# Kernel tuning notes

Measured on AMD Instinct MI355X. Metric: run time of the kernel, lower is better.

Reference implementation:

```python
"""Hybrid bidirectional encoder layer with parallel head groups (Hymba-style).

Each layer applies one mixer sub-layer:
  h = RMSNorm(x)
  u = h @ W_in   (one combined projection; its columns are partitioned into
                  differential-attention q/k/v, dilated-attention q/k/v and a
                  SiLU gate path of the full mixing width)
  A = differential attention (4 heads, ALiBi, QK-norm, per-head sub-norm)
  B = LongNet-style dilated sliding-window attention (8 heads, patterns
      (128,1),(512,4),(2048,16) merged by softmax denominators, ALiBi, QK-norm)
  x = x + (concat[A, B] * silu(z)) @ W_out
  x = x + sigmoid(RMSNorm(x) @ W_pg) * (p[i] @ W_pp)   (per-layer input embedding)

Inputs:  x (BATCH, SEQ, D_MODEL), p (DEPTH, BATCH, SEQ, 256), per-layer weights
         stacked over DEPTH.
Output:  (BATCH, SEQ, D_MODEL)
"""
import math
import jax, jax.numpy as jnp
from jax import lax
import numpy as np

D_MODEL = 1024
BATCH = 2
SEQ = 8192
DEPTH = 1

PLE_DIM = 256
HEAD_DIM = 64
DIFF_HEADS = 4
DIFF_QK = 2 * HEAD_DIM
DIFF_V = 2 * HEAD_DIM
DIFF_WIDTH = DIFF_HEADS * DIFF_V
DIL_HEADS = 8
DIL_WIDTH = DIL_HEADS * HEAD_DIM
DIL_PATTERNS = ((128, 1), (512, 4), (2048, 16))
MIX_WIDTH = DIFF_WIDTH + DIL_WIDTH
Q_BLOCK = 128
NORM_EPS = 1e-6
MASK_VALUE = -1e30

IN_SPLIT_SIZES = (
    DIFF_HEADS * DIFF_QK,
    DIFF_HEADS * DIFF_QK,
    DIFF_WIDTH,
    DIL_WIDTH,
    DIL_WIDTH,
    DIL_WIDTH,
    MIX_WIDTH,
)
IN_WIDTH = sum(IN_SPLIT_SIZES)
IN_SPLIT_IDX = tuple(int(v) for v in np.cumsum(IN_SPLIT_SIZES)[:-1])


def rms_norm(t, g):
    tf = t.astype(jnp.float32)
    y = tf * lax.rsqrt(jnp.mean(tf * tf, axis=-1, keepdims=True) + NORM_EPS)
    return (y * g.astype(jnp.float32)).astype(t.dtype)


def alibi_slopes(n_heads):
    return jnp.exp2(-8.0 * jnp.arange(1, n_heads + 1, dtype=jnp.float32) / n_heads)


def diff_attention(q, k, v, lam, slopes):
    """q, k: (B,S,H,2,Dh) normalised; v: (B,S,H,2Dh). Returns (B,S,H,2Dh)."""
    B, S, H, _, Dh = q.shape
    scale = Dh ** -0.5
    nqb = S // Q_BLOCK
    pos = jnp.arange(S)
    qb = q.reshape(B, nqb, Q_BLOCK, H, 2, Dh).transpose(1, 0, 2, 3, 4, 5)
    qpos = pos.reshape(nqb, Q_BLOCK)

    def block(args):
        qblk, qp = args
        s = jnp.einsum('bqhce,bkhce->bchqk', qblk, k).astype(jnp.float32) * scale
        dist = jnp.abs(qp[:, None] - pos[None, :]).astype(jnp.float32)
        s = s - slopes[:, None, None] * dist
        a = jax.nn.softmax(s, axis=-1)
        w = a[:, 0] - lam * a[:, 1]
        return jnp.einsum('bhqk,bkhe->bqhe', w.astype(v.dtype), v)

    out = lax.map(block, (qb, qpos))
    return out.transpose(1, 0, 2, 3, 4).reshape(B, S, H, 2 * Dh)


def dilated_branch(q, k, v, slopes, window, dilation):
    """Bidirectional dilated window attention for one (window, dilation) pattern.

    Query t attends to t + j*dilation for j in [-r, r], r = window // (2*dilation).
    Positions are split into `dilation` residue classes; inside each class the
    pattern is a radius-r band, evaluated with banded blocks of size r.
    q, k, v: (B,S,H,Dh). Returns output (B,S,H,Dh) and log-sum-exp (B,S,H).
    """
    B, S, H, Dh = q.shape
    r = window // (2 * dilation)
    blk = r
    unit = dilation * blk
    Lp = -(-S // unit) * unit
    n = Lp // dilation
    nb = n // blk
    scale = Dh ** -0.5

    def split(t):
        t = jnp.pad(t, ((0, 0), (0, Lp - S), (0, 0), (0, 0)))
        return t.reshape(B, nb, blk, dilation, H, Dh)

    def window3(t):
        tp = jnp.pad(t, ((0, 0), (1, 1), (0, 0), (0, 0), (0, 0), (0, 0)))
        return jnp.concatenate([tp[:, :-2], tp[:, 1:-1], tp[:, 2:]], axis=2)

    qs = split(q)
    kw = window3(split(k))
    vw = window3(split(v))

    qi = jnp.arange(nb)[:, None] * blk + jnp.arange(blk)[None, :]
    kj = (jnp.arange(nb)[:, None] - 1) * blk + jnp.arange(3 * blk)[None, :]
    rel = qi[:, :, None] - kj[:, None, :]
    kpos = kj[:, :, None] * dilation + jnp.arange(dilation)[None, None, :]
    key_ok = ((kj >= 0)[:, :, None] & (kpos < S)).transpose(0, 2, 1)
    mask = (jnp.abs(rel) <= r)[:, None, None] & key_ok[:, :, None, None, :]
    dist = (dilation * jnp.abs(rel)).astype(jnp.float32)[:, None, None]
    bias = -slopes[:, None, None] * dist

    s = jnp.einsum('bnqche,bnkche->bnchqk', qs, kw).astype(jnp.float32) * scale + bias
    s = jnp.where(mask, s, MASK_VALUE)
    m = jnp.max(s, axis=-1, keepdims=True)
    e = jnp.exp(s - m)
    l = jnp.sum(e, axis=-1, keepdims=True)
    o = jnp.einsum('bnchqk,bnkche->bnqche', e.astype(v.dtype), vw)
    inv_l = (1.0 / l[..., 0]).transpose(0, 1, 4, 2, 3)[..., None]
    o = (o.astype(jnp.float32) * inv_l).reshape(B, Lp, H, Dh)[:, :S]
    lse = (m[..., 0] + jnp.log(l[..., 0])).transpose(0, 1, 4, 2, 3).reshape(B, Lp, H)[:, :S]
    return o, lse


def dilated_attention(q, k, v, slopes):
    """Mixture of dilation patterns merged by their softmax denominators."""
    outs, lses = [], []
    for window, dilation in DIL_PATTERNS:
        o, lse = dilated_branch(q, k, v, slopes, window, dilation)
        outs.append(o)
        lses.append(lse)
    w = jax.nn.softmax(jnp.stack(lses, axis=0), axis=0)
    out = jnp.sum(w[..., None] * jnp.stack(outs, axis=0), axis=0)
    return out.astype(q.dtype)


def setup_inputs(seed: int = 0) -> dict:
    key = jax.random.key(seed)
    ks = jax.random.split(key, 20)
    f32 = jnp.float32

    def gain(k, n):
        return 1.0 + 0.02 * jax.random.normal(k, (DEPTH, n), f32)

    return {
        "x": jax.random.normal(ks[0], (BATCH, SEQ, D_MODEL), f32),
        "p": jax.random.normal(ks[1], (DEPTH, BATCH, SEQ, PLE_DIM), f32),
        "mix_norm_g": gain(ks[2], D_MODEL),
        "w_in": jax.random.normal(ks[3], (DEPTH, D_MODEL, IN_WIDTH), f32) * D_MODEL ** -0.5,
        "diff_q_norm_g": gain(ks[4], HEAD_DIM),
        "diff_k_norm_g": gain(ks[5], HEAD_DIM),
        "lambda_q1": 0.1 * jax.random.normal(ks[6], (DEPTH, HEAD_DIM), f32),
        "lambda_k1": 0.1 * jax.random.normal(ks[7], (DEPTH, HEAD_DIM), f32),
        "lambda_q2": 0.1 * jax.random.normal(ks[8], (DEPTH, HEAD_DIM), f32),
        "lambda_k2": 0.1 * jax.random.normal(ks[9], (DEPTH, HEAD_DIM), f32),
        "diff_sub_norm_g": gain(ks[10], DIFF_V),
        "dil_q_norm_g": gain(ks[11], HEAD_DIM),
        "dil_k_norm_g": gain(ks[12], HEAD_DIM),
        "w_out": jax.random.normal(ks[13], (DEPTH, MIX_WIDTH, D_MODEL), f32) * MIX_WIDTH ** -0.5,
        "ple_norm_g": gain(ks[14], D_MODEL),
        "w_ple_gate": jax.random.normal(ks[15], (DEPTH, D_MODEL, D_MODEL), f32) * D_MODEL ** -0.5,
        "w_ple_proj": jax.random.normal(ks[16], (DEPTH, PLE_DIM, D_MODEL), f32) * PLE_DIM ** -0.5,
    }


def reference(x, p, mix_norm_g, w_in, diff_q_norm_g, diff_k_norm_g,
              lambda_q1, lambda_k1, lambda_q2, lambda_k2, diff_sub_norm_g,
              dil_q_norm_g, dil_k_norm_g, w_out, ple_norm_g, w_ple_gate, w_ple_proj):
    B, S, _ = x.shape
    diff_slopes = alibi_slopes(DIFF_HEADS)
    dil_slopes = alibi_slopes(DIL_HEADS)
    for i in range(DEPTH):
        lam_init = 0.8 - 0.6 * math.exp(-0.3 * i)
        h = rms_norm(x, mix_norm_g[i])
        u = h @ w_in[i]
        dq, dk, dv, bq, bk, bv, z = jnp.split(u, IN_SPLIT_IDX, axis=-1)

        dq = rms_norm(dq.reshape(B, S, DIFF_HEADS, 2, HEAD_DIM), diff_q_norm_g[i])
        dk = rms_norm(dk.reshape(B, S, DIFF_HEADS, 2, HEAD_DIM), diff_k_norm_g[i])
        dv = dv.reshape(B, S, DIFF_HEADS, DIFF_V)
        lam = (jnp.exp(jnp.sum(lambda_q1[i].astype(jnp.float32) * lambda_k1[i].astype(jnp.float32)))
               - jnp.exp(jnp.sum(lambda_q2[i].astype(jnp.float32) * lambda_k2[i].astype(jnp.float32)))
               + lam_init)
        a = diff_attention(dq, dk, dv, lam, diff_slopes)
        a = rms_norm(a, diff_sub_norm_g[i]) * (1.0 - lam_init)
        a = a.reshape(B, S, DIFF_WIDTH)

        bq = rms_norm(bq.reshape(B, S, DIL_HEADS, HEAD_DIM), dil_q_norm_g[i])
        bk = rms_norm(bk.reshape(B, S, DIL_HEADS, HEAD_DIM), dil_k_norm_g[i])
        bv = bv.reshape(B, S, DIL_HEADS, HEAD_DIM)
        b = dilated_attention(bq, bk, bv, dil_slopes).reshape(B, S, DIL_WIDTH)

        y = jnp.concatenate([a, b], axis=-1) * jax.nn.silu(z)
        x = x + y @ w_out[i]

        gate = jax.nn.sigmoid(rms_norm(x, ple_norm_g[i]) @ w_ple_gate[i])
        x = x + gate * (p[i] @ w_ple_proj[i])
    return x
```

## Files before the change

### kernel.hip

```cpp
#include <hip/hip_runtime.h>
#include <hip/hip_cooperative_groups.h>
#include <cstdio>
#include <cstdint>
namespace cg = cooperative_groups;
constexpr size_t MiB = 1u << 20;
constexpr size_t WS_CTL = 0, CTL_ZERO_BYTES = 32768, WS_GAINS = 65536, WS_SSQ = 1 * MiB;
constexpr size_t WS_WIN = 2 * MiB, WS_WOUT = 10 * MiB, WS_WPG = 12 * MiB, WS_WPP = 14 * MiB;
constexpr size_t WS_XN = 16 * MiB;
constexpr size_t WS_PB = 48 * MiB;
constexpr size_t WS_QD = 56 * MiB, WS_KD = 72 * MiB, WS_VD = 88 * MiB, WS_QB = 104 * MiB, WS_KB = 120 * MiB, WS_VB = 136 * MiB;
constexpr size_t WS_ZS = 184 * MiB;
constexpr size_t WS_PP = 216 * MiB, WS_END = 248 * MiB;
namespace pg8 {
#define PG8_LAS __attribute__((address_space(3)))
typedef unsigned short bf16_t;
typedef short bf16x8 __attribute__((ext_vector_type(8)));
typedef float f32x4 __attribute__((ext_vector_type(4)));
typedef unsigned u32x4 __attribute__((ext_vector_type(4)));
constexpr int BM = 256, BK = 64, HALF = 128, HTB = HALF * BK * 2  , STAGE_BYTES = 8 * HTB, NXCD = 8, WGM = 8;

__host__ __device__ __forceinline__ int lds_byte(int r, int c) { const int st = (r >> 4) * 2 + (c >> 5), rr = r & 15, cc = c & 31, ob = rr * 64 + cc * 2; return st * 1024 + (ob ^ (((ob >> 9) & 1) << 5)); }
__host__ __device__ __forceinline__ void stage_rc(int b, int& R, int& C) { const int st = b / 1024, sb = b % 1024, swz = sb ^ (((sb >> 9) & 1) << 5); R = (st >> 1) * 16 + swz / 64; C = (st & 1) * 32 + (swz % 64) / 2; }
__host__ __device__ __forceinline__ int perm32(int rho) { const int n = rho >> 4, i = rho & 15; return 8 * (i >> 2) + 4 * n + (i & 3); }

// ... 309 lines not shown
      for (int t = 0; t < 2; ++t)
#pragma unroll
          for (int dt = 0; dt < 4; ++dt) va[t][dt] = 16384 + 256 * (8 * hi + 4 * t + q) + 16 * (((dt ^ q) << 2) | ((2 * blk + (pp >> 1)) ^ ((2 * hi + t) & 3))) + 8 * (pp & 1); }
    f32x16 o[4];
#pragma unroll
    for (int i = 0; i < 4; ++i) o[i] = f32x16{};
    float l = 0.f;
#define MFMA32(a_, b_, c_) __builtin_amdgcn_mfma_f32_32x32x16_bf16(a_, b_, c_, 0, 0, 0)
#define KFRAG(st_, mt_, ks_) (*(const LAS3 bf16x8*)((st_) + kbase + (mt_) * 4096 + (((2 * (ks_) + hi) ^ kx) << 4)))
#define VFRAG(st_, dt_, kk_) cat8(vtr((st_) + va[0][dt_] + 4096 * (kk_)), vtr((st_) + va[1][dt_] + 4096 * (kk_)))
#define PB_EL(SC, mt_, r_) { const float v_ = __builtin_amdgcn_exp2f(SC[mt_][r_]); SC[mt_][r_] = v_; ls += v_; }
#define PA_EL(SN, mt_, r_) { const float d_ = qrel - (float)(32 * (mt_) + ((r_) & 7) + 16 * ((r_) >> 3)); SN[mt_][r_] = __builtin_fmaf(-slope2, __builtin_fabsf(d_), SN[mt_][r_]); }
#define PACK8(SC, mt_, s8_) __builtin_bit_cast(bf16x8, (u32x4){pkbf(SC[mt_][s8_], SC[mt_][s8_ + 1]), pkbf(SC[mt_][s8_ + 2], SC[mt_][s8_ + 3]), pkbf(SC[mt_][s8_ + 4], SC[mt_][s8_ + 5]), pkbf(SC[mt_][s8_ + 6], SC[mt_][s8_ + 7])})
#define BFR(v_) __uint_as_float(pkbf((v_), 0.f) << 16)
    bf16x8 kxf[2];
#pragma unroll
    for (int mt = 0; mt < 2; ++mt) { const float fj = (float)(32 * mt + krow); u32x4 w; w.x = pkbf(fj, fj); w.y = pkbf(1.0f, 1.0f); w.z = pkbf(1.0f, 0.f); w.w = 0u; if (hi) w = (u32x4){0u, 0u, 0u, 0u}; kxf[mt] = __builtin_bit_cast(bf16x8, w); }
    const float s1_ = BFR(slope2), s2_ = BFR(slope2 - s1_);
    const unsigned sc_pos = pkbf(s1_, s2_), sc_neg = pkbf(-s1_, -s2_);
#define MKQX(X_, w0_) ({ const float X__ = (X_); const float x1_ = BFR(X__); const float r1_ = X__ - x1_; const float x2_ = BFR(r1_); const float x3_ = r1_ - x2_; \
        u32x4 w_; w_.x = (w0_); w_.y = pkbf(x1_, x2_); w_.z = pkbf(x3_, 0.f); w_.w = 0u; if (hi) w_ = (u32x4){0u, 0u, 0u, 0u}; __builtin_bit_cast(bf16x8, w_); })
    f32x16 SA[2], SB_[2];
    { const int t0 = TILE_OF(0), t1 = TILE_OF(1);
      DMA_K(lds, t0); DMA_V(lds, t0);
      DMA_K(lds + STAGE_B, t1);
      DRAIN_BAR();
      asm volatile("" : "+v"(qf[0]), "+v"(qf[1]), "+v"(qf[2]), "+v"(qf[3]));
#pragma unroll
      for (int mt = 0; mt < 2; ++mt) { SA[mt] = f32x16{};
#pragma unroll
          for (int ks = 0; ks < 4; ++ks) SA[mt] = MFMA32(KFRAG(lds, mt, ks), qf[ks], SA[mt]); }
      const float qrel = (float)(qpos - 64 * t0 - 8 * hi);
#pragma unroll
      for (int mt = 0; mt < 2; ++mt)
#pragma unroll
          for (int r = 0; r < 16; ++r) PA_EL(SA, mt, r);
      asm volatile("s_waitcnt lgkmcnt(0)\n\ts_barrier" ::: "memory");
    }
#define SBAR() __builtin_amdgcn_sched_barrier(0)
#define STEP(SC, SN, i_, GEN, PAR) { const int i = (i_);        \
        LAS3 unsigned char* stc = lds + (PAR) * STAGE_B; LAS3 unsigned char* stn = lds + (1 - (PAR)) * STAGE_B; \
        const int t1 = TILE_OF(i + 1); \
        if (i + 2 < nt) { const int t2 = TILE_OF(i + 2); DMA_K(stc, t2); }        \
        DMA_V(stn, t1);                                                            \
        float ls = 0.f; bf16x8 pf[4]; bf16x8 vfA[4], vfB[4]; bf16x8 kf[8]; \
        _Pragma("unroll") for (int j = 0; j < 4; ++j) kf[j] = KFRAG(stn, j & 1, j >> 1); \
        if (!(GEN)) { const bool left_ = t1 < tc0; const int qr_ = qpos - 64 * t1; const bf16x8 qxf = MKQX(-slope2 * (float)(left_ ? qr_ : -qr_), (left_ ? sc_pos : sc_neg)); \
            SN[0] = MFMA32(kxf[0], qxf, f32x16{}); PB_EL(SC, 0, 0); PB_EL(SC, 0, 1); SBAR(); \
            SN[1] = MFMA32(kxf[1], qxf, f32x16{}); PB_EL(SC, 0, 2); PB_EL(SC, 0, 3); SBAR(); \
        } else { PB_EL(SC, 0, 0); PB_EL(SC, 0, 1); PB_EL(SC, 0, 2); PB_EL(SC, 0, 3); SBAR(); } \
        _Pragma("unroll") for (int j = 0; j < 8; ++j) { const int mt = j & 1, ks = j >> 1; \
            if (j == 0) { _Pragma("unroll") for (int j2 = 4; j2 < 8; ++j2) kf[j2] = KFRAG(stn, j2 & 1, j2 >> 1); } \
            if (j == 4) { _Pragma("unroll") for (int dt = 0; dt < 4; ++dt) vfA[dt] = VFRAG(stc, dt, 0); } \
            SN[mt] = MFMA32(kf[j], qf[ks], (((GEN) && ks == 0) ? f32x16{} : SN[mt])); \
            if (j < 6) { PB_EL(SC, 0, 4 + 2 * j); PB_EL(SC, 0, 5 + 2 * j); } \
            if (j == 1) pf[0] = PACK8(SC, 0, 0); \
            if (j == 5) pf[1] = PACK8(SC, 0, 8); \
            SBAR(); } \
        const float qrel = (float)(qpos - 64 * t1 - 8 * hi); \
        _Pragma("unroll") for (int g = 0; g < 4; ++g) { \
            _Pragma("unroll") for (int dt = 0; dt < 4; ++dt) { const int s_ = 4 * g + dt; \
                if (dt == 0 && g < 3) { _Pragma("unroll") for (int d2 = 0; d2 < 4; ++d2) { if (g & 1) vfA[d2] = VFRAG(stc, d2, g + 1); else vfB[d2] = VFRAG(stc, d2, g + 1); } } \
                o[dt] = MFMA32(((g & 1) ? vfB[dt] : vfA[dt]), pf[g], o[dt]); \
                if (s_ < 4) { PB_EL(SC, 1, 2 * s_); PB_EL(SC, 1, 2 * s_ + 1); if (s_ == 3) pf[2] = PACK8(SC, 1, 0); } \
                else if (s_ < 12) { PB_EL(SC, 1, 4 + s_); if (s_ == 11) pf[3] = PACK8(SC, 1, 8); } \
                if (GEN) { PA_EL(SN, (s_ >> 3), 2 * (s_ & 7)); PA_EL(SN, (s_ >> 3), 2 * (s_ & 7) + 1); } \
                SBAR(); } } \
        l += ls; \
        DRAIN_BAR(); }
#define TAIL(SC, i_) { const int i = (i_); LAS3 unsigned char* stc = lds + (i & 1) * STAGE_B; float ls = 0.f; bf16x8 pf[4]; \
        _Pragma("unroll") for (int mt = 0; mt < 2; ++mt) { _Pragma("unroll") for (int r = 0; r < 16; ++r) PB_EL(SC, mt, r); pf[2 * mt] = PACK8(SC, mt, 0); pf[2 * mt + 1] = PACK8(SC, mt, 8); } \
        l += ls; SBAR(); \
        _Pragma("unroll") for (int kk = 0; kk < 4; ++kk) { bf16x8 vf[4]; _Pragma("unroll") for (int dt = 0; dt < 4; ++dt) vf[dt] = VFRAG(stc, dt, kk); \
            _Pragma("unroll") for (int dt = 0; dt < 4; ++dt) o[dt] = MFMA32(vf[dt], pf[kk], o[dt]); SBAR(); } \
        asm volatile("s_waitcnt vmcnt(0) lgkmcnt(0)\n\ts_barrier" ::: "memory"); }
    STEP(SA, SB_, 0, true, 0);
    SA[0] = SB_[0]; SA[1] = SB_[1];
    int ii = 1;
    for (; ii + 2 < nt; ii += 2) {
        STEP(SA, SB_, ii, false, 1);
        STEP(SB_, SA, ii + 1, false, 0);
    }
    if (ii + 1 < nt) {
        STEP(SA, SB_, ii, false, 1);
        SA[0] = SB_[0]; SA[1] = SB_[1];
    }
    TAIL(SA, nt - 1);
#undef TAIL
#undef STEP
#undef SBAR
#undef DMA16
#undef DMA_K
#undef DMA_V
#undef DRAIN_BAR
#undef BFR
#undef MKQX
#undef PACK8
#undef PA_EL
#undef PB_EL
#undef VFRAG
#undef KFRAG
#undef MFMA32
#undef TILE_OF
    l += __shfl_xor(l, 32);
    const float inv = 1.0f / l;
    LAS3 float* xch = (LAS3 float*)(lds + XCH_OFF) + wq * 4096 + lane;
    if (strm == 1) {
#pragma unroll
        for (int dt = 0; dt < 4; ++dt)
#pragma unroll
            for (int r = 0; r < 16; ++r) xch[(dt * 16 + r) * 64] = o[dt][r] * inv;
    }
    __syncthreads();
    if (strm == 0) {
        float ss = 0.f;
#pragma unroll
        for (int dt = 0; dt < 4; ++dt)
#pragma unroll
            for (int r = 0; r < 16; ++r) { const float v = o[dt][r] * inv - P.lam * xch[(dt * 16 + r) * 64]; o[dt][r] = v; ss += v * v; }
        ss += __shfl_xor(ss, 32);
        const float rs = rsqrtf(ss * (1.0f / 128.0f) + NORM_EPS) * 0.8f;
        const size_t rowoff = ((size_t)b * S + qpos) * 1024 + h * 128;
#pragma unroll
        for (int dt = 0; dt < 4; ++dt)
#pragma unroll
            for (int rg = 0; rg < 4; ++rg) { const int d0 = 32 * dt + 8 * rg + 4 * hi;
                const f32x4 gs = *(const f32x4*)(P.gsub + d0); const u32x2 zw = *(const u32x2*)(P.ZS + rowoff + d0);
                u32x2 w; w.x = pkbf(o[dt][4 * rg] * rs * gs[0] * bflo(zw.x), o[dt][4 * rg + 1] * rs * gs[1] * bfhi(zw.x));
                w.y = pkbf(o[dt][4 * rg + 2] * rs * gs[2] * bflo(zw.y), o[dt][4 * rg + 3] * rs * gs[3] * bfhi(zw.y));
                *(u32x2*)(P.Y + rowoff + d0) = w; }
    }
}

constexpr int DB_ML = 65536, DB_WV = 67584;
__device__ __forceinline__ void dil_block(int item, LAS3 unsigned char* lds, const AttnP& P) {
    int tid_ = threadIdx.x; asm volatile("" : "+v"(tid_));
    const int lane = tid_ & 63, r32 = lane & 31, hi = lane >> 5; const int wid = __builtin_amdgcn_readfirstlane(tid_ >> 6);
    const int b = item >> 7, hh = (item >> 4) & 7, T0 = (item & 15) * 512;
    const float slope2 = __builtin_amdgcn_exp2f(-(float)(hh + 1)) * LOG2E;
    const bf16_t* Qh = P.QB + (size_t)(b * 8 + hh) * S * 64 + 8 * hi;
    const bf16_t* Kh = P.KB + (size_t)(b * 8 + hh) * S * 64 + (lane & 7) * 8;
    const bf16_t* Vh = P.VB + (size_t)(b * 8 + hh) * S * 64 + (lane & 7) * 8;
    const int krow = perm23(r32);
    LAS3 unsigned char* wlds = lds + (wid < 7 ? DB_WV + wid * 8192 : 135168);
    const int kfo = 4096 + krow * 128, kfx = (krow >> 1) & 7;
    int wv[4], wk[4], va[2][2];
#pragma unroll
    for (int i = 0; i < 4; ++i) { wv[i] = offv((lane >> 3) + 8 * i, lane & 7); wk[i] = swz((lane >> 3) + 8 * i, lane & 7); }
    { const int blk = (lane >> 4) & 1, q = (lane & 15) >> 2, pp = lane & 3;
#pragma unroll
      for (int t = 0; t < 2; ++t)
#pragma unroll
          for (int dt = 0; dt < 2; ++dt) va[t][dt] = offv(8 * hi + 4 * t + q, 4 * dt + 2 * blk + (pp >> 1)) + 8 * (pp & 1); }
#define GPARAMS(g_, pt_, dsh_, cls_, i0_, nb_, it_) { const int tk_ = (g_) / 5; it_ = (g_) - 5 * tk_; pt_ = tk_ >> 1; dsh_ = 2 * pt_; const int k_ = wid + 8 * (tk_ & 1); \
        cls_ = k_ & ((1 << dsh_) - 1); i0_ = (T0 >> dsh_) + 32 * (k_ >> dsh_); const int tt_ = (it_ == 0) ? 2 : (it_ <= 2 ? it_ - 1 : it_); nb_ = i0_ - 64 + 32 * tt_; }
#define GLOADT(dsh_, cls_, nb_) { const int nmax_ = (S >> (dsh_)) - 1; int nk_ = (nb_) + krow; nk_ = nk_ < 0 ? 0 : (nk_ > nmax_ ? nmax_ : nk_); \
        (void)nk_; \
        _Pragma("unroll") for (int i = 0; i < 4; ++i) { int nv_ = (nb_) + (lane >> 3) + 8 * i; nv_ = nv_ < 0 ? 0 : (nv_ > nmax_ ? nmax_ : nv_); const size_t ro_ = (size_t)((cls_) + (nv_ << (dsh_))) * 64; \
            krN[i] = *(const u32x4*)(Kh + ro_); vrN[i] = *(const u32x4*)(Vh + ro_); } }
#define GLOADQ(dsh_, cls_, i0_) { const bf16_t* qg_ = Qh + (size_t)((cls_) + (((i0_) + r32) << (dsh_))) * 64; \
        _Pragma("unroll") for (int ks = 0; ks < 4; ++ks) qfN[ks] = *(const bf16x8*)(qg_ + 16 * ks); }
    bf16x8 qfN[4], qf[4]; u32x4 krN[4], vrN[4];
    int ptc, dshc, clsc, i0c, nbc, itc;
    GPARAMS(0, ptc, dshc, clsc, i0c, nbc, itc);
    GLOADQ(dshc, clsc, i0c); GLOADT(dshc, clsc, nbc);
    f32x16 o[2]; o[0] = f32x16{}; o[1] = f32x16{};
    float l = 0.f;
#pragma nounroll
    for (int g = 0; g < 30; ++g) {
        u32x4 kr[4], vr[4];
#pragma unroll
        for (int i = 0; i < 4; ++i) { kr[i] = krN[i]; vr[i] = vrN[i]; }
        const int pt = ptc, dsh = dshc, cls = clsc, i0 = i0c, nbase = nbc, it = itc;
        if (it == 0) {
#pragma unroll
            for (int i = 0; i < 4; ++i) qf[i] = qfN[i];
            o[0] = f32x16{}; o[1] = f32x16{}; l = 0.f; }
        if (g + 1 < 30) { GPARAMS(g + 1, ptc, dshc, clsc, i0c, nbc, itc); GLOADT(dshc, clsc, nbc); if (itc == 0) GLOADQ(dshc, clsc, i0c); }
        const int qidx = i0 + r32, qpos = cls + (qidx << dsh), pr = qpos - T0;
        const float slope_d = slope2 * (float)(1 << dsh);
        {
            const bool tile_ok = (nbase >= 0 && nbase < (S >> dsh));
#pragma unroll
            for (int i = 0; i < 4; ++i) { *(LAS3 u32x4*)(wlds + 4096 + wk[i]) = kr[i]; *(LAS3 u32x4*)(wlds + wv[i]) = vr[i]; }
            bf16x8 ka[4];
#pragma unroll
            for (int ks = 0; ks < 4; ++ks) ka[ks] = *(const LAS3 bf16x8*)(wlds + kfo + (((2 * ks + hi) ^ kfx) << 4));
            f32x16 p = f32x16{};
#pragma unroll
            for (int ks = 0; ks < 4; ++ks) p = __builtin_amdgcn_mfma_f32_32x32x16_bf16(ka[ks], qf[ks], p, 0, 0, 0);
            const float base = (float)(nbase + 8 * hi - qidx), lim = tile_ok ? 64.0f : -1.0f;
            float ls = 0.f;
            if (tile_ok && (it == 0 || it == 2 || it == 3)) {
#pragma unroll
                for (int r = 0; r < 16; ++r) { const float ad = __builtin_fabsf(base + (float)((r & 7) + 16 * (r >> 3))); p[r] = __builtin_amdgcn_exp2f(__builtin_fmaf(-slope_d, ad, p[r])); ls += p[r]; }
            } else {
#pragma unroll
                for (int r = 0; r < 16; ++r) { const float ad = __builtin_fabsf(base + (float)((r & 7) + 16 * (r >> 3))); const float sv = __builtin_fmaf(-slope_d, ad, p[r]); p[r] = __builtin_amdgcn_exp2f((ad <= lim) ? sv : NEG_BIG); ls += p[r]; }
            }
            l += ls;
            bf16x8 pf[2];
#pragma unroll
            for (int s = 0; s < 2; ++s) { u32x4 w; w.x = pkbf(p[8 * s], p[8 * s + 1]); w.y = pkbf(p[8 * s + 2], p[8 * s + 3]); w.z = pkbf(p[8 * s + 4], p[8 * s + 5]); w.w = pkbf(p[8 * s + 6], p[8 * s + 7]); pf[s] = __builtin_bit_cast(bf16x8, w); }
#pragma unroll
            for (int dt = 0; dt < 2; ++dt)
#pragma unroll
                for (int s = 0; s < 2; ++s) { const bf16x8 av = cat8(vtr(wlds + va[0][dt] + 2048 * s), vtr(wlds + va[1][dt] + 2048 * s)); o[dt] = __builtin_amdgcn_mfma_f32_32x32x16_bf16(av, pf[s], o[dt], 0, 0, 0); }
        }
        if (it == 4) {
            l += __shfl_xor(l, 32);
            LAS3 unsigned char* orow = lds + pr * 128; const int sw = (pr ^ (pr >> 4)) & 15;
            LAS3 float* ml = (LAS3 float*)(lds + DB_ML) + pr - 1;
            if (pt > 0) {
                l += ml[1];
#pragma unroll
                for (int dt = 0; dt < 2; ++dt)
#pragma unroll
                    for (int rg = 0; rg < 4; ++rg) { const u32x2 w = *(const LAS3 u32x2*)(orow + (((8 * dt + 2 * rg + hi) ^ sw) << 3));
                        o[dt][4 * rg] += bflo(w.x); o[dt][4 * rg + 1] += bfhi(w.x); o[dt][4 * rg + 2] += bflo(w.y); o[dt][4 * rg + 3] += bfhi(w.y); }
            }
            if (pt < 2) {
                if (hi == 0) ml[1] = l;
#pragma unroll
                for (int dt = 0; dt < 2; ++dt)
#pragma unroll
                    for (int rg = 0; rg < 4; ++rg) { u32x2 w; w.x = pkbf(o[dt][4 * rg], o[dt][4 * rg + 1]); w.y = pkbf(o[dt][4 * rg + 2], o[dt][4 * rg + 3]); *(LAS3 u32x2*)(orow + (((8 * dt + 2 * rg + hi) ^ sw) << 3)) = w; }
            } else {
                const float inv = 1.0f / l;
                const size_t rowoff = ((size_t)b * S + qpos) * 1024 + 512 + hh * 64;
#pragma unroll
                for (int dt = 0; dt < 2; ++dt)
#pragma unroll
                    for (int rg = 0; rg < 4; ++rg) { const int d0 = 32 * dt + 8 * rg + 4 * hi; const u32x2 zw = *(const u32x2*)(P.ZS + rowoff + d0);
                        u32x2 w; w.x = pkbf(o[dt][4 * rg] * inv * bflo(zw.x), o[dt][4 * rg + 1] * inv * bfhi(zw.x)); w.y = pkbf(o[dt][4 * rg + 2] * inv * bflo(zw.y), o[dt][4 * rg + 3] * inv * bfhi(zw.y));
                        *(u32x2*)(P.Y + rowoff + d0) = w; }
            }
            if (g == 9 || g == 19 || g == 29) __syncthreads();
        }
    }
#undef GLOADQ
#undef GLOADT
#undef GPARAMS
}
}

#define GAS __attribute__((address_space(1)))
#define LAS __attribute__((address_space(3)))
typedef unsigned short bf16;
typedef unsigned v4u __attribute__((ext_vector_type(4)));
typedef float f32x4 __attribute__((ext_vector_type(4)));
constexpr int NWAVES = 8;
constexpr int BATCH = 2, T = 8192, DM = 1024, M = BATCH * T, NIN = 4096, PLE = 256;
constexpr int LDS_BYTES = 147456;
constexpr int N_DIFF_ITEMS = 512, N_DIL_ITEMS = 256;
constexpr int CW_BAR = 1024;
#define RLX_AGENT __ATOMIC_RELAXED, __HIP_MEMORY_SCOPE_AGENT
#define XB_TMO      128
#define XB_XCNT(j)  (256  + 64 * (j))
#define XB_XSUB(j)  (1280 + 64 * (j))
#define XB_XGEN(j)  (2304 + 64 * (j))
#define XB_TOP      3328
#define XB_TOPGEN   3392
#define XCD_BAR_WORDS 3456
#define XB_SPIN_CAP (1u << 18)

__device__ __forceinline__ unsigned xb_ld(unsigned* p)              { return __hip_atomic_load(p, __ATOMIC_RELAXED, __HIP_MEMORY_SCOPE_AGENT); }
__device__ __forceinline__ unsigned xb_add(unsigned* p, unsigned v) { return __hip_atomic_fetch_add(p, v, __ATOMIC_RELAXED, __HIP_MEMORY_SCOPE_AGENT); }
__device__ __forceinline__ unsigned xb_xcc_id() { return (unsigned)__builtin_amdgcn_s_getreg((3 << 11) | 20) & 0xFu; }
#define XB_SPIN(cond, bar) do { unsigned _sp = 0; while (cond) { __builtin_amdgcn_s_sleep(1); \
    if ((++_sp & 255u) == 0u) { if (xb_ld(&(bar)[XB_TMO])) break; if (_sp > XB_SPIN_CAP) { atomicAdd(&(bar)[XB_TMO], 1u); break; } } } } while (0)

struct XcdBarrier {
    unsigned* bar; unsigned x;
    volatile LAS unsigned* st;
};

__device__ __forceinline__ XcdBarrier xcd_barrier_post(unsigned* bar, volatile LAS unsigned* st) {
    XcdBarrier b; b.bar = bar; b.x = xb_xcc_id(); b.st = st;
    if (threadIdx.x == 0) (void)xb_add(&bar[XB_XCNT(b.x)], 1u);
    return b;
}
__device__ __forceinline__ void xcd_barrier_complete(unsigned* bar, unsigned x, unsigned& nloc, unsigned& nx) {
    const unsigned G = gridDim.x * gridDim.y * gridDim.z;
    unsigned sum, cnt, mine, sp = 0u;
    for (;;) {
        sum = 0u; cnt = 0u; mine = 0u;
#pragma unroll
        for (unsigned j = 0; j < 16; ++j) { const unsigned c = xb_ld(&bar[XB_XCNT(j)]); sum += c; cnt += (c > 0u) ? 1u : 0u; mine = (j == x) ? c : mine; }
        if (sum == G) break;
        __builtin_amdgcn_s_sleep(1);
        if ((++sp & 255u) == 0u) { if (xb_ld(&bar[XB_TMO])) break; if (sp > XB_SPIN_CAP) { atomicAdd(&bar[XB_TMO], 1u); break; } }
    }
    nloc = mine > 0u ? mine : 1u; nx = cnt > 0u ? cnt : 1u;
}

__device__ __forceinline__ void xcd_barrier(const XcdBarrier& b) {
    asm volatile("s_waitcnt vmcnt(0)" ::: "memory");
    __syncthreads();
    if (threadIdx.x == 0) {
        unsigned* bar = b.bar;
        __builtin_amdgcn_s_waitcnt(0);
        unsigned nloc = b.st[0], nx = b.st[1];
        if (nloc == 0u) { xcd_barrier_complete(bar, b.x, nloc, nx); b.st[0] = nloc; b.st[1] = nx; }
        const unsigned old = xb_add(&bar[XB_XSUB(b.x)], 1u);
        const unsigned gen = old / nloc;
        if (old + 1u == (gen + 1u) * nloc) {
            __builtin_amdgcn_fence(__ATOMIC_RELEASE, "agent");
            asm volatile("s_waitcnt vmcnt(0)" ::: "memory");
            const unsigned og = xb_add(&bar[XB_TOP], 1u);
            const unsigned tg = og / nx;
            if (og + 1u == (tg + 1u) * nx) xb_add(&bar[XB_TOPGEN], 1u);
            else XB_SPIN(xb_ld(&bar[XB_TOPGEN]) == tg, bar);
            __builtin_amdgcn_fence(__ATOMIC_ACQUIRE, "agent");
            xb_add(&bar[XB_XGEN(b.x)], 1u);
            asm volatile("s_waitcnt vmcnt(0)" ::: "memory");
        } else {
            XB_SPIN(xb_ld(&bar[XB_XGEN(b.x)]) == gen, bar);
            __builtin_amdgcn_fence(__ATOMIC_ACQUIRE, "agent");
            asm volatile("s_waitcnt vmcnt(0)" ::: "memory");
        }
    }
    __syncthreads();
}


__device__ __forceinline__ float wave_sum(float v) {
#pragma unroll
    for (int o = 1; o < 64; o <<= 1) v += __shfl_xor(v, o);
    return v;
}
__device__ __forceinline__ float wave_max(float v) {
#pragma unroll
    for (int o = 1; o < 64; o <<= 1) v = fmaxf(v, __shfl_xor(v, o));
    return v;
}
__device__ __forceinline__ void p0_transpose_item(const float* W, int K, int N, bf16* WT, const float* gk, LAS float* scr, int item, int lane) {
    const int nblk = N / 32, kb = item / nblk, nb = item % nblk, k0 = 64 * kb, n0 = 32 * nb;
    const int R0 = (n0 & ~255) + 128 * ((n0 >> 5) & 1) + 32 * ((n0 >> 6) & 3);
    float wv_[32];
#pragma unroll
    for (int i = 0; i < 32; ++i) wv_[i] = __builtin_nontemporal_load(&W[(size_t)(k0 + 2 * i + (lane >> 5)) * N + n0 + (lane & 31)]);
    if (gk) {
#pragma unroll
        for (int i = 0; i < 32; ++i) wv_[i] *= gk[k0 + 2 * i + (lane >> 5)];
    }
#pragma unroll
    for (int i = 0; i < 32; ++i) scr[(2 * i + (lane >> 5)) * 33 + (lane & 31)] = wv_[i];
    asm volatile("s_waitcnt lgkmcnt(0)" ::: "memory");
    const int c = lane & 7;
#pragma unroll
    for (int j = 0; j < 4; ++j) { const int n = (lane >> 3) + 8 * j; const LAS float* s = scr + (8 * c) * 33 + n;
        v4u o; o.x = pg8::pkbf(s[0 * 33], s[1 * 33]); o.y = pg8::pkbf(s[2 * 33], s[3 * 33]); o.z = pg8::pkbf(s[4 * 33], s[5 * 33]); o.w = pg8::pkbf(s[6 * 33], s[7 * 33]);
        const int rho = 16 * ((n >> 2) & 1) + 4 * (n >> 3) + (n & 3);
        *(v4u*)(WT + (size_t)(R0 + rho) * K + k0 + 8 * c) = o; }
    asm volatile("s_waitcnt lgkmcnt(0)" ::: "memory");
}

struct Args { const float* in[17]; float* out; unsigned char* ws; };

__global__ void __launch_bounds__(NWAVES * 64, 2) hymba_fwd(Args args) {
    extern __shared__ __attribute__((aligned(16))) unsigned char lds_raw[];
    cg::grid_group grid = cg::this_grid();
    LAS unsigned char* lds = (LAS unsigned char*)lds_raw;
    const int tid = threadIdx.x, lane = tid & 63, wave = __builtin_amdgcn_readfirstlane(tid >> 6);
    const int G = gridDim.x;
    unsigned char* ws = args.ws;
    const float* x = args.in[0]; const float* pin = args.in[1]; const float* g_mix = args.in[2]; const float* w_in = args.in[3];
    const float* g_dq = args.in[4]; const float* g_dk = args.in[5];
    const float* lq1 = args.in[6]; const float* lk1 = args.in[7]; const float* lq2 = args.in[8]; const float* lk2 = args.in[9];
    const float* g_sub = args.in[10]; const float* g_bq = args.in[11]; const float* g_bk = args.in[12];
    const float* w_out = args.in[13]; const float* g_ple = args.in[14]; const float* w_pg = args.in[15]; const float* w_pp = args.in[16];
    float* out = args.out;
    bf16* WIN = (bf16*)(ws + WS_WIN); bf16* WOUT = (bf16*)(ws + WS_WOUT); bf16* WPG = (bf16*)(ws + WS_WPG); bf16* WPP = (bf16*)(ws + WS_WPP);
    bf16* XN = (bf16*)(ws + WS_XN); bf16* PB = (bf16*)(ws + WS_PB); bf16* Y = XN;
    bf16* QD = (bf16*)(ws + WS_QD); bf16* KD = (bf16*)(ws + WS_KD); bf16* VD = (bf16*)(ws + WS_VD);
    bf16* QB = (bf16*)(ws + WS_QB); bf16* KB = (bf16*)(ws + WS_KB); bf16* VB = (bf16*)(ws + WS_VB);
    bf16* ZS = (bf16*)(ws + WS_ZS); bf16* X1B = ZS; bf16* PP = (bf16*)(ws + WS_PP);
    float* SSQ = (float*)(ws + WS_SSQ);
    unsigned* ctl = (unsigned*)(ws + WS_CTL);

    if (tid < 32) ((LAS unsigned*)(lds + 131072))[tid] = 0u;
    __syncthreads();
    const XcdBarrier bar = xcd_barrier_post(ctl + CW_BAR, (volatile LAS unsigned*)(lds + 131072 + 32));
    if (ws == nullptr) grid.sync();
    {
        int tl0_ = threadIdx.x; asm volatile("" : "+v"(tl0_)); const int lane = tl0_ & 63;
        if (blockIdx.x == 0 && wave == 0) { float* gt = (float*)(ws + WS_GAINS); gt[lane] = g_dq[lane] * pg8::QSCALE; gt[64 + lane] = g_dk[lane]; gt[128 + lane] = g_bq[lane] * pg8::QSCALE; gt[192 + lane] = g_bk[lane]; }
        LAS float* scr = (LAS float*)(lds + wave * 16384);
        const int gw = blockIdx.x * NWAVES + wave, NGW = G * NWAVES;
        constexpr int I_IN = (DM / 64) * (NIN / 32), I_SQ = (DM / 64) * (DM / 32), I_PP = (PLE / 64) * (DM / 32);
        constexpr int NITEMS = I_IN + 2 * I_SQ + I_PP;
        for (int it = gw; it < NITEMS; it += NGW) {
            int r = it;
            if (r < I_IN) { p0_transpose_item(w_in, DM, NIN, WIN, nullptr, scr, r, lane); continue; } r -= I_IN;
            if (r < I_SQ) { p0_transpose_item(w_out, DM, DM, WOUT, nullptr, scr, r, lane); continue; } r -= I_SQ;
            if (r < I_SQ) { p0_transpose_item(w_pg, DM, DM, WPG, g_ple, scr, r, lane); continue; } r -= I_SQ;
            p0_transpose_item(w_pp, PLE, DM, WPP, nullptr, scr, r, lane);
        }
        for (int m0 = gw; m0 < M; m0 += 2 * NGW) {
            const int m1 = (m0 + NGW < M) ? m0 + NGW : m0;
            const f32x4* xr0 = (const f32x4*)(x + (size_t)m0 * DM) + lane; const f32x4* xr1 = (const f32x4*)(x + (size_t)m1 * DM) + lane; const f32x4* gr = (const f32x4*)g_mix + lane;
            f32x4 v0[4], v1[4]; float s0 = 0.f, s1 = 0.f;
#pragma unroll
            for (int j = 0; j < 4; ++j) { v0[j] = xr0[64 * j]; v1[j] = xr1[64 * j]; }
            const f32x4 pv0 = __builtin_nontemporal_load((const f32x4*)(pin + (size_t)m0 * PLE) + lane), pv1 = __builtin_nontemporal_load((const f32x4*)(pin + (size_t)m1 * PLE) + lane);
#pragma unroll
            for (int j = 0; j < 4; ++j) { s0 += pg8::dot4(v0[j]); s1 += pg8::dot4(v1[j]); }
            const float rs0 = rsqrtf(wave_sum(s0) * (1.0f / DM) + pg8::NORM_EPS), rs1 = rsqrtf(wave_sum(s1) * (1.0f / DM) + pg8::NORM_EPS);
            unsigned long long* o80 = (unsigned long long*)(XN + (size_t)m0 * DM) + lane; unsigned long long* o81 = (unsigned long long*)(XN + (size_t)m1 * DM) + lane;
#pragma unroll
            for (int j = 0; j < 4; ++j) { const f32x4 gg = gr[64 * j]; const f32x4 w0 = v0[j] * rs0 * gg, w1 = v1[j] * rs1 * gg;
                o80[64 * j] = (unsigned long long)pg8::pkbf(w0[0], w0[1]) | ((unsigned long long)pg8::pkbf(w0[2], w0[3]) << 32);
                o81[64 * j] = (unsigned long long)pg8::pkbf(w1[0], w1[1]) | ((unsigned long long)pg8::pkbf(w1[2], w1[3]) << 32); }
            *((unsigned long long*)(PB + (size_t)m0 * PLE) + lane) = (unsigned long long)pg8::pkbf(pv0[0], pv0[1]) | ((unsigned long long)pg8::pkbf(pv0[2], pv0[3]) << 32);
            *((unsigned long long*)(PB + (size_t)m1 * PLE) + lane) = (unsigned long long)pg8::pkbf(pv1[0], pv1[1]) | ((unsigned long long)pg8::pkbf(pv1[2], pv1[3]) << 32);
        }
    }
    xcd_barrier(bar);

    {
        pg8::Gemm g{XN, WIN, M, NIN, DM}; pg8::StaticOrder So; So.init(M, NIN, G, (int)blockIdx.x);
        pg8::EpiIn E{ws, (const float*)(ws + WS_GAINS)};
        pg8::gemm_phase<pg8::EpiIn, pg8::StaticOrder, true, true>(lds, g, So, E);
        pg8::Gemm g2{PB, WPP, M, DM, PLE}; pg8::StaticOrder S2; S2.init(M, DM, G, (int)blockIdx.x);
        pg8::EpiPlain E2{PP, DM};
        pg8::gemm_phase<pg8::EpiPlain, pg8::StaticOrder, true, true>(lds, g2, S2, E2);
    }
    xcd_barrier(bar);

    {
        int tl_ = threadIdx.x; asm volatile("" : "+v"(tl_)); const int lane = tl_ & 63, tid = tl_;
        att::AttnP P; P.QD = QD; P.KD = KD; P.VD = VD; P.QB = QB; P.KB = KB; P.VB = VB; P.ZS = ZS; P.Y = Y; P.gsub = g_sub;
        const float s1 = wave_sum(lq1[lane] * lk1[lane]), s2 = wave_sum(lq2[lane] * lk2[lane]);
        P.lam = __expf(s1) - __expf(s2) + 0.2f;
        const float mq = wave_max(fabsf(g_dq[lane])), mk = wave_max(fabsf(g_dk[lane]));
        const float bound = 2.0f * (8.0f * mq * mk * 1.02f) + 25.0f;
#pragma unroll
        for (int h = 0; h < 4; ++h) { const float d = ceilf(bound * (float)(4 << (2 * h))); P.Dh[h] = __builtin_amdgcn_readfirstlane(d > 16384.f ? 16384 : (int)d); }
        LAS int* qslot = (LAS int*)(lds + 131072 + 64);
        for (;;) {
            if (tid == 0) *qslot = (int)atomicAdd(ctl, 1u);
            __syncthreads();
            const int it = __builtin_amdgcn_readfirstlane(*qslot);
            __syncthreads();
            if (it >= N_DIFF_ITEMS + N_DIL_ITEMS) break;
            if (it < 256) att::diff_item(it, lds, P);
            else if (it < 256 + N_DIL_ITEMS) {
                if (tid == 0) { const unsigned q0_ = xb_xcc_id() & 7u; int item_ = 0;
                    for (unsigned q_ = 0; q_ < 8u; ++q_) { const unsigned hq_ = (q0_ + q_) & 7u; const unsigned j_ = atomicAdd(ctl + 64 * (1 + hq_), 1u);
                        if (j_ < 32u) { item_ = (int)(((j_ >> 4) << 7) | (hq_ << 4) | (j_ & 15u)); break; } }
                    qslot[1] = item_; }
                __syncthreads();
                const int ditem = __builtin_amdgcn_readfirstlane(qslot[1]);
                att::dil_block(ditem, lds, P);
            }
            else att::diff_item(it - N_DIL_ITEMS, lds, P);
        }
    }
    xcd_barrier(bar);

    {
        pg8::Gemm g{Y, WOUT, M, DM, DM}; pg8::StaticOrder So; So.init(M, DM, G, (int)blockIdx.x);
        pg8::EpiRes E{x, X1B, SSQ};
        pg8::gemm_phase<pg8::EpiRes, pg8::StaticOrder, true, true>(lds, g, So, E);
    }
    xcd_barrier(bar);

    {
        pg8::Gemm g{X1B, WPG, M, DM, DM}; pg8::StaticOrder So; So.init(M, DM, G, (int)blockIdx.x);
        pg8::EpiGate E{out, X1B, PP, SSQ};
        pg8::gemm_phase<pg8::EpiGate, pg8::StaticOrder, true, true>(lds, g, So, E);
    }
}

extern "C" void kernel_launch(void* const* d_in, const int* in_sizes, int n_in, void* d_out, int out_size, void* d_ws, size_t ws_size, hipStream_t stream) {
    static int grid = 0;
    if (grid == 0) {
        if (n_in != 17 || out_size != M * DM || ws_size < WS_END) { fprintf(stderr, "kernel_launch: unexpected problem shape (n_in %d, out %d, ws %zu)\n", n_in, out_size, ws_size); grid = -1; return; }
        int dev = 0, cus = 0, per_cu = 0;
        hipGetDevice(&dev); hipDeviceGetAttribute(&cus, hipDeviceAttributeMultiprocessorCount, dev);
        if (hipFuncSetAttribute((const void*)hymba_fwd, hipFuncAttributeMaxDynamicSharedMemorySize, LDS_BYTES) != hipSuccess) { fprintf(stderr, "kernel_launch: hipFuncSetAttribute failed\n"); grid = -1; return; }
        if (hipOccupancyMaxActiveBlocksPerMultiprocessor(&per_cu, (const void*)hymba_fwd, NWAVES * 64, LDS_BYTES) != hipSuccess || per_cu < 1) { fprintf(stderr, "kernel_launch: occupancy query gave %d\n", per_cu); per_cu = 1; }
        (void)hipGetLastError();
        grid = cus * per_cu;
    }
    if (grid < 0) return;
    (void)hipMemsetAsync((char*)d_ws + WS_CTL, 0, CTL_ZERO_BYTES, stream);
    Args a{};
    for (int i = 0; i < 17; ++i) a.in[i] = (const float*)d_in[i];
    a.out = (float*)d_out; a.ws = (unsigned char*)d_ws;
    void* kargs[] = {&a};
    const hipError_t e = hipLaunchCooperativeKernel((const void*)hymba_fwd, dim3(grid), dim3(NWAVES * 64), kargs, LDS_BYTES, stream);
    if (e != hipSuccess) fprintf(stderr, "kernel_launch: cooperative launch failed: %s (grid %d)\n", hipGetErrorString(e), grid);
}
```

Before: 540.7 us.

## Share K/V tiles across paired query blocks in dilated attention and drop XCD-aware item queue

The dilated-attention block is restructured from a flat 30-step schedule into per-pattern runs in which each wave processes two adjacent 32-query blocks over a shared stream of K/V tiles. Each K/V tile is loaded and staged in LDS once and then used by both query blocks, so the first two patterns need 6 tile loads instead of 10. V fragments are hoisted and reused across both passes. The XCD-affine per-head work queue is replaced by direct item indexing, which gives up L2 locality across heads and adds register pressure from the doubled accumulators.

Measured after the change: 538.1 us. Within noise of the previous version (-0.5%).

```diff
diff --git a/kernel.hip b/kernel.hip
--- a/kernel.hip
+++ b/kernel.hip
@@ -485,95 +485,70 @@
       for (int t = 0; t < 2; ++t)
 #pragma unroll
           for (int dt = 0; dt < 2; ++dt) va[t][dt] = offv(8 * hi + 4 * t + q, 4 * dt + 2 * blk + (pp >> 1)) + 8 * (pp & 1); }
-#define GPARAMS(g_, pt_, dsh_, cls_, i0_, nb_, it_) { const int tk_ = (g_) / 5; it_ = (g_) - 5 * tk_; pt_ = tk_ >> 1; dsh_ = 2 * pt_; const int k_ = wid + 8 * (tk_ & 1); \
-        cls_ = k_ & ((1 << dsh_) - 1); i0_ = (T0 >> dsh_) + 32 * (k_ >> dsh_); const int tt_ = (it_ == 0) ? 2 : (it_ <= 2 ? it_ - 1 : it_); nb_ = i0_ - 64 + 32 * tt_; }
-#define GLOADT(dsh_, cls_, nb_) { const int nmax_ = (S >> (dsh_)) - 1; int nk_ = (nb_) + krow; nk_ = nk_ < 0 ? 0 : (nk_ > nmax_ ? nmax_ : nk_); \
-        (void)nk_; \
-        _Pragma("unroll") for (int i = 0; i < 4; ++i) { int nv_ = (nb_) + (lane >> 3) + 8 * i; nv_ = nv_ < 0 ? 0 : (nv_ > nmax_ ? nmax_ : nv_); const size_t ro_ = (size_t)((cls_) + (nv_ << (dsh_))) * 64; \
+#define DLOAD(nb_) { _Pragma("unroll") for (int i = 0; i < 4; ++i) { int nv_ = (nb_) + (lane >> 3) + 8 * i; nv_ = nv_ < 0 ? 0 : (nv_ > nmax ? nmax : nv_); const size_t ro_ = (size_t)(cls + (nv_ << dsh)) * 64; \
             krN[i] = *(const u32x4*)(Kh + ro_); vrN[i] = *(const u32x4*)(Vh + ro_); } }
-#define GLOADQ(dsh_, cls_, i0_) { const bf16_t* qg_ = Qh + (size_t)((cls_) + (((i0_) + r32) << (dsh_))) * 64; \
-        _Pragma("unroll") for (int ks = 0; ks < 4; ++ks) qfN[ks] = *(const bf16x8*)(qg_ + 16 * ks); }
-    bf16x8 qfN[4], qf[4]; u32x4 krN[4], vrN[4];
-    int ptc, dshc, clsc, i0c, nbc, itc;
-    GPARAMS(0, ptc, dshc, clsc, i0c, nbc, itc);
-    GLOADQ(dshc, clsc, i0c); GLOADT(dshc, clsc, nbc);
-    f32x16 o[2]; o[0] = f32x16{}; o[1] = f32x16{};
-    float l = 0.f;
+#define DPASS(QF, O, L, QIDX) { f32x16 p = f32x16{}; \
+        _Pragma("unroll") for (int ks = 0; ks < 4; ++ks) p = __builtin_amdgcn_mfma_f32_32x32x16_bf16(ka[ks], QF[ks], p, 0, 0, 0); \
+        const float base = (float)(nbase + 8 * hi - (QIDX)); float ls = 0.f; \
+        _Pragma("unroll") for (int r = 0; r < 16; ++r) { const float ad = __builtin_fabsf(base + (float)((r & 7) + 16 * (r >> 3))); const float sv = __builtin_fmaf(-slope_d, ad, p[r]); p[r] = __builtin_amdgcn_exp2f((ad <= lim) ? sv : NEG_BIG); ls += p[r]; } \
+        L += ls; \
+        bf16x8 pf[2]; \
+        _Pragma("unroll") for (int s = 0; s < 2; ++s) { u32x4 w; w.x = pkbf(p[8 * s], p[8 * s + 1]); w.y = pkbf(p[8 * s + 2], p[8 * s + 3]); w.z = pkbf(p[8 * s + 4], p[8 * s + 5]); w.w = pkbf(p[8 * s + 6], p[8 * s + 7]); pf[s] = __builtin_bit_cast(bf16x8, w); } \
+        _Pragma("unroll") for (int s = 0; s < 2; ++s) _Pragma("unroll") for (int dt = 0; dt < 2; ++dt) O[dt] = __builtin_amdgcn_mfma_f32_32x32x16_bf16(vfr[dt][s], pf[s], O[dt], 0, 0, 0); }
+#define DMERGE(O, L, QIDX) { float l_ = L + __shfl_xor(L, 32); const int qpos = cls + ((QIDX) << dsh), pr = qpos - T0; \
+        LAS3 unsigned char* orow = lds + pr * 128; const int sw = (pr ^ (pr >> 4)) & 15; LAS3 float* ml = (LAS3 float*)(lds + DB_ML) + pr; \
+        if (pt > 0) { l_ += ml[0]; \
+            _Pragma("unroll") for (int dt = 0; dt < 2; ++dt) _Pragma("unroll") for (int rg = 0; rg < 4; ++rg) { const u32x2 w = *(const LAS3 u32x2*)(orow + (((8 * dt + 2 * rg + hi) ^ sw) << 3)); \
+                O[dt][4 * rg] += bflo(w.x); O[dt][4 * rg + 1] += bfhi(w.x); O[dt][4 * rg + 2] += bflo(w.y); O[dt][4 * rg + 3] += bfhi(w.y); } } \
+        if (pt < 2) { if (hi == 0) ml[0] = l_; \
+            _Pragma("unroll") for (int dt = 0; dt < 2; ++dt) _Pragma("unroll") for (int rg = 0; rg < 4; ++rg) { u32x2 w; w.x = pkbf(O[dt][4 * rg], O[dt][4 * rg + 1]); w.y = pkbf(O[dt][4 * rg + 2], O[dt][4 * rg + 3]); *(LAS3 u32x2*)(orow + (((8 * dt + 2 * rg + hi) ^ sw) << 3)) = w; } \
+        } else { const float inv = 1.0f / l_; const size_t rowoff = ((size_t)b * S + qpos) * 1024 + 512 + hh * 64; \
+            _Pragma("unroll") for (int dt = 0; dt < 2; ++dt) _Pragma("unroll") for (int rg = 0; rg < 4; ++rg) { const int d0 = 32 * dt + 8 * rg + 4 * hi; const u32x2 zw = *(const u32x2*)(P.ZS + rowoff + d0); \
+                u32x2 w; w.x = pkbf(O[dt][4 * rg] * inv * bflo(zw.x), O[dt][4 * rg + 1] * inv * bfhi(zw.x)); w.y = pkbf(O[dt][4 * rg + 2] * inv * bflo(zw.y), O[dt][4 * rg + 3] * inv * bfhi(zw.y)); \
+                *(u32x2*)(P.Y + rowoff + d0) = w; } } }
 #pragma nounroll
-    for (int g = 0; g < 30; ++g) {
-        u32x4 kr[4], vr[4];
-#pragma unroll
-        for (int i = 0; i < 4; ++i) { kr[i] = krN[i]; vr[i] = vrN[i]; }
-        const int pt = ptc, dsh = dshc, cls = clsc, i0 = i0c, nbase = nbc, it = itc;
-        if (it == 0) {
-#pragma unroll
-            for (int i = 0; i < 4; ++i) qf[i] = qfN[i];
-            o[0] = f32x16{}; o[1] = f32x16{}; l = 0.f; }
-        if (g + 1 < 30) { GPARAMS(g + 1, ptc, dshc, clsc, i0c, nbc, itc); GLOADT(dshc, clsc, nbc); if (itc == 0) GLOADQ(dshc, clsc, i0c); }
-        const int qidx = i0 + r32, qpos = cls + (qidx << dsh), pr = qpos - T0;
+    for (int run = 0; run < 4; ++run) {
+        const int pt = run < 2 ? run : 2, dsh = 2 * pt, nmax = (S >> dsh) - 1;
+        const bool hasB = run < 2;
+        const int cls = pt == 0 ? 0 : (pt == 1 ? (wid & 3) : wid + 8 * (run - 2));
+        const int i0 = pt == 0 ? T0 + 64 * wid : (pt == 1 ? (T0 >> 2) + 64 * (wid >> 2) : (T0 >> 4));
+        const int ntile = hasB ? 6 : 5;
         const float slope_d = slope2 * (float)(1 << dsh);
-        {
-            const bool tile_ok = (nbase >= 0 && nbase < (S >> dsh));
+        const int qidxA = i0 + r32, qidxB = i0 + 32 + r32;
+        bf16x8 qfA[4], qfB[4]; u32x4 krN[4], vrN[4];
+        { const bf16_t* qa = Qh + (size_t)(cls + (qidxA << dsh)) * 64; const bf16_t* qb_ = Qh + (size_t)(cls + ((hasB ? qidxB : qidxA) << dsh)) * 64;
+#pragma unroll
+          for (int ks = 0; ks < 4; ++ks) { qfA[ks] = *(const bf16x8*)(qa + 16 * ks); qfB[ks] = *(const bf16x8*)(qb_ + 16 * ks); } }
+        DLOAD(i0 - 64);
+        f32x16 oA[2], oB[2]; oA[0] = f32x16{}; oA[1] = f32x16{}; oB[0] = f32x16{}; oB[1] = f32x16{};
+        float lA = 0.f, lB = 0.f;
+#pragma nounroll
+        for (int t = 0; t < ntile; ++t) {
+            u32x4 kr[4], vr[4];
+#pragma unroll
+            for (int i = 0; i < 4; ++i) { kr[i] = krN[i]; vr[i] = vrN[i]; }
+            const int nbase = i0 - 64 + 32 * t;
+            if (t + 1 < ntile) DLOAD(nbase + 32);
+            const bool tile_ok = (nbase >= 0 && nbase <= nmax); const float lim = tile_ok ? 64.0f : -1.0f;
 #pragma unroll
             for (int i = 0; i < 4; ++i) { *(LAS3 u32x4*)(wlds + 4096 + wk[i]) = kr[i]; *(LAS3 u32x4*)(wlds + wv[i]) = vr[i]; }
-            bf16x8 ka[4];
+            bf16x8 ka[4], vfr[2][2];
 #pragma unroll
             for (int ks = 0; ks < 4; ++ks) ka[ks] = *(const LAS3 bf16x8*)(wlds + kfo + (((2 * ks + hi) ^ kfx) << 4));
-            f32x16 p = f32x16{};
-#pragma unroll
-            for (int ks = 0; ks < 4; ++ks) p = __builtin_amdgcn_mfma_f32_32x32x16_bf16(ka[ks], qf[ks], p, 0, 0, 0);
-            const float base = (float)(nbase + 8 * hi - qidx), lim = tile_ok ? 64.0f : -1.0f;
-            float ls = 0.f;
-            if (tile_ok && (it == 0 || it == 2 || it == 3)) {
-#pragma unroll
-                for (int r = 0; r < 16; ++r) { const float ad = __builtin_fabsf(base + (float)((r & 7) + 16 * (r >> 3))); p[r] = __builtin_amdgcn_exp2f(__builtin_fmaf(-slope_d, ad, p[r])); ls += p[r]; }
-            } else {
-#pragma unroll
-                for (int r = 0; r < 16; ++r) { const float ad = __builtin_fabsf(base + (float)((r & 7) + 16 * (r >> 3))); const float sv = __builtin_fmaf(-slope_d, ad, p[r]); p[r] = __builtin_amdgcn_exp2f((ad <= lim) ? sv : NEG_BIG); ls += p[r]; }
-            }
-            l += ls;
-            bf16x8 pf[2];
-#pragma unroll
-            for (int s = 0; s < 2; ++s) { u32x4 w; w.x = pkbf(p[8 * s], p[8 * s + 1]); w.y = pkbf(p[8 * s + 2], p[8 * s + 3]); w.z = pkbf(p[8 * s + 4], p[8 * s + 5]); w.w = pkbf(p[8 * s + 6], p[8 * s + 7]); pf[s] = __builtin_bit_cast(bf16x8, w); }
 #pragma unroll
             for (int dt = 0; dt < 2; ++dt)
 #pragma unroll
-                for (int s = 0; s < 2; ++s) { const bf16x8 av = cat8(vtr(wlds + va[0][dt] + 2048 * s), vtr(wlds + va[1][dt] + 2048 * s)); o[dt] = __builtin_amdgcn_mfma_f32_32x32x16_bf16(av, pf[s], o[dt], 0, 0, 0); }
+                for (int s = 0; s < 2; ++s) vfr[dt][s] = cat8(vtr(wlds + va[0][dt] + 2048 * s), vtr(wlds + va[1][dt] + 2048 * s));
+            if (t <= 4) DPASS(qfA, oA, lA, qidxA);
+            if (hasB && t >= 1) DPASS(qfB, oB, lB, qidxB);
         }
-        if (it == 4) {
-            l += __shfl_xor(l, 32);
-            LAS3 unsigned char* orow = lds + pr * 128; const int sw = (pr ^ (pr >> 4)) & 15;
-            LAS3 float* ml = (LAS3 float*)(lds + DB_ML) + pr - 1;
-            if (pt > 0) {
-                l += ml[1];
-#pragma unroll
-                for (int dt = 0; dt < 2; ++dt)
-#pragma unroll
-                    for (int rg = 0; rg < 4; ++rg) { const u32x2 w = *(const LAS3 u32x2*)(orow + (((8 * dt + 2 * rg + hi) ^ sw) << 3));
-                        o[dt][4 * rg] += bflo(w.x); o[dt][4 * rg + 1] += bfhi(w.x); o[dt][4 * rg + 2] += bflo(w.y); o[dt][4 * rg + 3] += bfhi(w.y); }
-            }
-            if (pt < 2) {
-                if (hi == 0) ml[1] = l;
-#pragma unroll
-                for (int dt = 0; dt < 2; ++dt)
-#pragma unroll
-                    for (int rg = 0; rg < 4; ++rg) { u32x2 w; w.x = pkbf(o[dt][4 * rg], o[dt][4 * rg + 1]); w.y = pkbf(o[dt][4 * rg + 2], o[dt][4 * rg + 3]); *(LAS3 u32x2*)(orow + (((8 * dt + 2 * rg + hi) ^ sw) << 3)) = w; }
-            } else {
-                const float inv = 1.0f / l;
-                const size_t rowoff = ((size_t)b * S + qpos) * 1024 + 512 + hh * 64;
-#pragma unroll
-                for (int dt = 0; dt < 2; ++dt)
-#pragma unroll
-                    for (int rg = 0; rg < 4; ++rg) { const int d0 = 32 * dt + 8 * rg + 4 * hi; const u32x2 zw = *(const u32x2*)(P.ZS + rowoff + d0);
-                        u32x2 w; w.x = pkbf(o[dt][4 * rg] * inv * bflo(zw.x), o[dt][4 * rg + 1] * inv * bfhi(zw.x)); w.y = pkbf(o[dt][4 * rg + 2] * inv * bflo(zw.y), o[dt][4 * rg + 3] * inv * bfhi(zw.y));
-                        *(u32x2*)(P.Y + rowoff + d0) = w; }
-            }
-            if (g == 9 || g == 19 || g == 29) __syncthreads();
-        }
-    }
-#undef GLOADQ
-#undef GLOADT
-#undef GPARAMS
+        DMERGE(oA, lA, qidxA);
+        if (hasB) DMERGE(oB, lB, qidxB);
+        if (run != 2) __syncthreads();
+    }
+#undef DMERGE
+#undef DPASS
+#undef DLOAD
 }
 }
 
@@ -778,15 +753,7 @@
             __syncthreads();
             if (it >= N_DIFF_ITEMS + N_DIL_ITEMS) break;
             if (it < 256) att::diff_item(it, lds, P);
-            else if (it < 256 + N_DIL_ITEMS) {
-                if (tid == 0) { const unsigned q0_ = xb_xcc_id() & 7u; int item_ = 0;
-                    for (unsigned q_ = 0; q_ < 8u; ++q_) { const unsigned hq_ = (q0_ + q_) & 7u; const unsigned j_ = atomicAdd(ctl + 64 * (1 + hq_), 1u);
-                        if (j_ < 32u) { item_ = (int)(((j_ >> 4) << 7) | (hq_ << 4) | (j_ & 15u)); break; } }
-                    qslot[1] = item_; }
-                __syncthreads();
-                const int ditem = __builtin_amdgcn_readfirstlane(qslot[1]);
-                att::dil_block(ditem, lds, P);
-            }
+            else if (it < 256 + N_DIL_ITEMS) att::dil_block(it - 256, lds, P);
             else att::diff_item(it - N_DIL_ITEMS, lds, P);
         }
     }
```
